# Kernel optimization log

Hardware: AMD Instinct MI355X
Metric: run time of the kernel (lower is better)

Reference implementation:

```python
"""One post-norm (DeepNorm) hybrid decoder layer with two parallel causal token mixers.

The mixers are multi-head latent attention (DeepSeek-V3 style: low-rank q and kv latents plus
a decoupled rotary key) and differential attention (Diff-Transformer style). They read the same
residual-stream input and share ONE combined input projection, whose columns also hold the two
per-channel branch gates. Each branch is projected to D_MODEL, the branches are merged by sigmoid
gates, and ONE output projection follows. Then x <- LayerNorm(alpha*x + mixer(x)) and
x <- LayerNorm(alpha*x + SwiGLU(x)).

Inputs: x (BATCH, SEQ, D_MODEL) float32 and per-layer weights stacked on a leading DEPTH axis.
Output: (BATCH, SEQ, D_MODEL).
"""
import math
import jax, jax.numpy as jnp
from jax import lax
import numpy as np

D_MODEL = 2048
BATCH = 2
SEQ = 4096
DEPTH = 1

MLA_HEADS = 8
MLA_Q_RANK = 512
MLA_KV_RANK = 512
MLA_NOPE_DIM = 128
MLA_ROPE_DIM = 64
MLA_V_DIM = 128
DIFF_HEADS = 8
DIFF_QK_DIM = 64
DIFF_V_DIM = 2 * DIFF_QK_DIM
D_FF = -(-8 * D_MODEL // (3 * 256)) * 256
ROPE_THETA = 10000.0
Q_BLOCK = 128
ALPHA = (2 * DEPTH) ** 0.25
BETA = (8 * DEPTH) ** -0.25
RMS_EPS = 1e-6
SUBLN_EPS = 1e-5
LN_EPS = 1e-5

IN_SIZES = (
    MLA_Q_RANK,
    MLA_KV_RANK,
    MLA_ROPE_DIM,
    DIFF_HEADS * 2 * DIFF_QK_DIM,
    DIFF_HEADS * 2 * DIFF_QK_DIM,
    DIFF_HEADS * DIFF_V_DIM,
    D_MODEL,
    D_MODEL,
)
IN_WIDTH = sum(IN_SIZES)


def _rms_norm(x, g, eps):
    xf = x.astype(jnp.float32)
    y = xf * lax.rsqrt(jnp.mean(xf * xf, axis=-1, keepdims=True) + eps)
    return (y * g.astype(jnp.float32)).astype(x.dtype)


def _layer_norm(x, g, b):
    xf = x.astype(jnp.float32)
    mu = jnp.mean(xf, axis=-1, keepdims=True)
    xc = xf - mu
    var = jnp.mean(xc * xc, axis=-1, keepdims=True)
    y = xc * lax.rsqrt(var + LN_EPS) * g.astype(jnp.float32) + b.astype(jnp.float32)
    return y.astype(x.dtype)


def _rope_tables(seq, dim):
    inv_freq = 1.0 / (ROPE_THETA ** (jnp.arange(0, dim, 2, dtype=jnp.float32) / dim))
    ang = jnp.arange(seq, dtype=jnp.float32)[:, None] * inv_freq[None, :]
    return jnp.cos(ang), jnp.sin(ang)


def _apply_rope(x, cos, sin):
    xf = x.astype(jnp.float32)
    x1, x2 = jnp.split(xf, 2, axis=-1)
    shape = (1, cos.shape[0]) + (1,) * (x.ndim - 3) + (cos.shape[1],)
    c = cos.reshape(shape)
    s = sin.reshape(shape)
    return jnp.concatenate([x1 * c - x2 * s, x2 * c + x1 * s], axis=-1).astype(x.dtype)


def _causal_multimap_attention(q, k, v, coef, scale):
    """q, k: (B, S, H, M, Dk) with M softmax maps per head; v: (B, S, H, Dv); coef: (M,).
    out[t] = sum_{s<=t} (sum_m coef[m] * softmax_s(scale * q_m[t].k_m[s])) v[s].
    Swept over blocks of Q_BLOCK query rows with a causal mask."""
    B, S, H, M, Dk = q.shape
    Dv = v.shape[-1]
    nb = S // Q_BLOCK
    q_blocks = jnp.moveaxis(q.reshape(B, nb, Q_BLOCK, H, M, Dk), 1, 0)
    k_pos = jnp.arange(S)
    coef32 = coef.astype(jnp.float32)

    def block(args):
        qb, i = args
        s = jnp.einsum('bqhmd,bkhmd->bhmqk', qb, k,
                       preferred_element_type=jnp.float32) * scale
        q_pos = i * Q_BLOCK + jnp.arange(Q_BLOCK)
        causal = k_pos[None, :] <= q_pos[:, None]
        s = jnp.where(causal, s, -jnp.inf)
        p = jax.nn.softmax(s, axis=-1)
        w = jnp.einsum('bhmqk,m->bhqk', p, coef32)
        o = jnp.einsum('bhqk,bkhd->bqhd', w.astype(v.dtype), v,
                       preferred_element_type=jnp.float32)
        return o.astype(v.dtype)

    out = lax.map(block, (q_blocks, jnp.arange(nb)))
    return jnp.moveaxis(out, 0, 1).reshape(B, S, H, Dv)


def _mla_branch(c_q, c_kv, k_rope, q_norm_g, w_uq, kv_norm_g, w_ukv, cos, sin):
    B, S, _ = c_q.shape
    q = (_rms_norm(c_q, q_norm_g, RMS_EPS) @ w_uq).reshape(B, S, MLA_HEADS, MLA_NOPE_DIM + MLA_ROPE_DIM)
    q_nope, q_pe = jnp.split(q, [MLA_NOPE_DIM], axis=-1)
    q_pe = _apply_rope(q_pe, cos, sin)
    kv = (_rms_norm(c_kv, kv_norm_g, RMS_EPS) @ w_ukv).reshape(B, S, MLA_HEADS, MLA_NOPE_DIM + MLA_V_DIM)
    k_nope, v = jnp.split(kv, [MLA_NOPE_DIM], axis=-1)
    k_pe = _apply_rope(k_rope, cos, sin)
    k_pe = jnp.broadcast_to(k_pe[:, :, None, :], (B, S, MLA_HEADS, MLA_ROPE_DIM))
    q_full = jnp.concatenate([q_nope, q_pe], axis=-1)[:, :, :, None, :]
    k_full = jnp.concatenate([k_nope, k_pe], axis=-1)[:, :, :, None, :]
    scale = (MLA_NOPE_DIM + MLA_ROPE_DIM) ** -0.5
    out = _causal_multimap_attention(q_full, k_full, v, jnp.ones((1,), jnp.float32), scale)
    return out.reshape(B, S, MLA_HEADS * MLA_V_DIM)


def _diff_branch(dq, dk, dv, lq1, lk1, lq2, lk2, subln_g, lambda_init, cos, sin):
    B, S, _ = dq.shape
    q = _apply_rope(dq.reshape(B, S, DIFF_HEADS, 2, DIFF_QK_DIM), cos, sin)
    k = _apply_rope(dk.reshape(B, S, DIFF_HEADS, 2, DIFF_QK_DIM), cos, sin)
    v = dv.reshape(B, S, DIFF_HEADS, DIFF_V_DIM)
    lam = (jnp.exp(jnp.sum(lq1.astype(jnp.float32) * lk1.astype(jnp.float32)))
           - jnp.exp(jnp.sum(lq2.astype(jnp.float32) * lk2.astype(jnp.float32)))
           + lambda_init)
    coef = jnp.stack([jnp.ones_like(lam), -lam])
    out = _causal_multimap_attention(q, k, v, coef, DIFF_QK_DIM ** -0.5)
    out = _rms_norm(out, subln_g, SUBLN_EPS) * (1.0 - lambda_init)
    return out.reshape(B, S, DIFF_HEADS * DIFF_V_DIM)


def setup_inputs(seed: int = 0) -> dict:
    key = jax.random.key(seed)
    ks = jax.random.split(key, 20)
    f32 = jnp.float32

    def nrm(k, shape, scale):
        return jax.random.normal(k, shape, f32) * scale

    def gain(k, shape):
        return 1.0 + 0.02 * jax.random.normal(k, shape, f32)

    L = DEPTH
    mla_out = MLA_HEADS * MLA_V_DIM
    diff_out = DIFF_HEADS * DIFF_V_DIM
    return {
        'x': jax.random.normal(ks[0], (BATCH, SEQ, D_MODEL), f32),
        'w_in': nrm(ks[1], (L, D_MODEL, IN_WIDTH), D_MODEL ** -0.5),
        'mla_q_norm': gain(ks[2], (L, MLA_Q_RANK)),
        'mla_w_uq': nrm(ks[3], (L, MLA_Q_RANK, MLA_HEADS * (MLA_NOPE_DIM + MLA_ROPE_DIM)), MLA_Q_RANK ** -0.5),
        'mla_kv_norm': gain(ks[4], (L, MLA_KV_RANK)),
        'mla_w_ukv': nrm(ks[5], (L, MLA_KV_RANK, MLA_HEADS * (MLA_NOPE_DIM + MLA_V_DIM)), MLA_KV_RANK ** -0.5),
        'diff_lambda_q1': nrm(ks[6], (L, DIFF_QK_DIM), 0.1),
        'diff_lambda_k1': nrm(ks[7], (L, DIFF_QK_DIM), 0.1),
        'diff_lambda_q2': nrm(ks[8], (L, DIFF_QK_DIM), 0.1),
        'diff_lambda_k2': nrm(ks[9], (L, DIFF_QK_DIM), 0.1),
        'diff_subln': gain(ks[10], (L, DIFF_V_DIM)),
        'w_branch_a': nrm(ks[11], (L, mla_out, D_MODEL), BETA * mla_out ** -0.5),
        'w_branch_b': nrm(ks[12], (L, diff_out, D_MODEL), BETA * diff_out ** -0.5),
        'w_out': nrm(ks[13], (L, D_MODEL, D_MODEL), BETA * D_MODEL ** -0.5),
        'ln1_g': gain(ks[14], (L, D_MODEL)),
        'ln1_b': nrm(ks[15], (L, D_MODEL), 0.02),
        'w_ffn_in': nrm(ks[16], (L, D_MODEL, 2 * D_FF), D_MODEL ** -0.5),
        'w_ffn_down': nrm(ks[17], (L, D_FF, D_MODEL), BETA * D_FF ** -0.5),
        'ln2_g': gain(ks[18], (L, D_MODEL)),
        'ln2_b': nrm(ks[19], (L, D_MODEL), 0.02),
    }


def reference(x, w_in, mla_q_norm, mla_w_uq, mla_kv_norm, mla_w_ukv,
              diff_lambda_q1, diff_lambda_k1, diff_lambda_q2, diff_lambda_k2, diff_subln,
              w_branch_a, w_branch_b, w_out, ln1_g, ln1_b,
              w_ffn_in, w_ffn_down, ln2_g, ln2_b):
    S = x.shape[1]
    cos_a, sin_a = _rope_tables(S, MLA_ROPE_DIM)
    cos_b, sin_b = _rope_tables(S, DIFF_QK_DIM)
    split_at = np.cumsum(IN_SIZES)[:-1].tolist()
    h = x
    for l in range(DEPTH):
        lambda_init = 0.8 - 0.6 * math.exp(-0.3 * l)
        proj = h @ w_in[l]
        c_q, c_kv, k_rope, dq, dk, dv, g_a, g_b = jnp.split(proj, split_at, axis=-1)
        y_a = _mla_branch(c_q, c_kv, k_rope, mla_q_norm[l], mla_w_uq[l],
                          mla_kv_norm[l], mla_w_ukv[l], cos_a, sin_a) @ w_branch_a[l]
        y_b = _diff_branch(dq, dk, dv, diff_lambda_q1[l], diff_lambda_k1[l],
                           diff_lambda_q2[l], diff_lambda_k2[l], diff_subln[l],
                           lambda_init, cos_b, sin_b) @ w_branch_b[l]
        mixed = (jax.nn.sigmoid(g_a) * y_a + jax.nn.sigmoid(g_b) * y_b) @ w_out[l]
        h = _layer_norm(ALPHA * h + mixed, ln1_g[l], ln1_b[l])
        gate, up = jnp.split(h @ w_ffn_in[l], 2, axis=-1)
        ffn = (jax.nn.silu(gate) * up) @ w_ffn_down[l]
        h = _layer_norm(ALPHA * h + ffn, ln2_g[l], ln2_b[l])
    return h
```

## Files before the change

kernel.hip:

```cpp
#include <hip/hip_runtime.h>
#include <hip/hip_cooperative_groups.h>
#include <cstdio>
#include <cstdint>
#include <cmath>
namespace cg = cooperative_groups;

#define LAS __attribute__((address_space(3)))
typedef unsigned short bf16_t;
typedef short bf16x8 __attribute__((ext_vector_type(8)));
typedef float f32x4 __attribute__((ext_vector_type(4)));
typedef float f32x2 __attribute__((ext_vector_type(2)));
typedef float f32x16 __attribute__((ext_vector_type(16)));
typedef unsigned u32x4 __attribute__((ext_vector_type(4)));
typedef unsigned u32x2 __attribute__((ext_vector_type(2)));

constexpr int T = 8192, SEQ = 4096, DM = 2048, DFF = 5632, INW = 8256;
constexpr float ALPHA = 1.189207115002721f;
constexpr float LOG2E = 1.4426950408889634f;
constexpr float QS_MLA = 0.07216878364870322f * LOG2E;
constexpr float QS_DIF = 0.125f * LOG2E;
constexpr int NWAVES = 8, NTHR = 512;
constexpr int LDS_BYTES = 131072 + 64;

constexpr size_t MiB = 1u << 20;
constexpr size_t WS_ROPE = 1 * MiB;
constexpr size_t WS_SSQ = 2 * MiB, WS_SSKV = 2 * MiB + 512 * 1024;
constexpr size_t WS_WIN = 4 * MiB;
constexpr size_t WS_WDV = 33 * MiB;
constexpr size_t WS_WUQ = 37 * MiB;
constexpr size_t WS_WUK = 39 * MiB;
constexpr size_t WS_WUV = 40 * MiB;
constexpr size_t WS_WBA = 41 * MiB, WS_WBB = 45 * MiB;
constexpr size_t WS_WOUT = 49 * MiB;
constexpr size_t WS_WFI = 57 * MiB;
constexpr size_t WS_WFD = 101 * MiB;
constexpr size_t WS_XB = 124 * MiB;
constexpr size_t WS_MLAO = 124 * MiB, WS_DIFO = 140 * MiB;
constexpr size_t WS_H1B = 124 * MiB;
constexpr size_t WS_CQ = 156 * MiB, WS_CKV = 164 * MiB;
constexpr size_t WS_QD = 172 * MiB, WS_KD = 188 * MiB, WS_VDT = 204 * MiB;
constexpr size_t WS_QM = 220 * MiB, WS_KM = 244 * MiB, WS_VMT = 268 * MiB;
constexpr size_t WS_GA = 284 * MiB, WS_GB = 316 * MiB;
constexpr size_t WS_TMP = 172 * MiB;
constexpr size_t WS_MIX = 236 * MiB;
constexpr size_t WS_PRE = 284 * MiB;
constexpr size_t WS_H1 = 172 * MiB;
constexpr size_t WS_ACT = 236 * MiB;
constexpr size_t WS_END = 352 * MiB;

struct Params {
    const float* x; const float* w_in; const float* qn; const float* w_uq; const float* kvn; const float* w_ukv;
    const float* lq1; const float* lk1; const float* lq2; const float* lk2; const float* subln;
    const float* w_ba; const float* w_bb; const float* w_out; const float* ln1g; const float* ln1b;
    const float* w_fi; const float* w_fd; const float* ln2g; const float* ln2b;
    float* out; unsigned char* ws;
    float inv_freq[32];
    int ph_lo, ph_hi;
};

typedef __bf16 bf16x2_t __attribute__((ext_vector_type(2)));
__device__ __forceinline__ unsigned cvt_pk_bf16(float lo, float hi) { f32x2 v = {lo, hi}; bf16x2_t b = __builtin_convertvector(v, bf16x2_t); return __builtin_bit_cast(unsigned, b); }
__device__ __forceinline__ u32x4 pack8(f32x4 a, f32x4 b) { u32x4 w; w.x = cvt_pk_bf16(a[0], a[1]); w.y = cvt_pk_bf16(a[2], a[3]); w.z = cvt_pk_bf16(b[0], b[1]); w.w = cvt_pk_bf16(b[2], b[3]); return w; }
__device__ __forceinline__ void unpack8(u32x4 w, f32x4& a, f32x4& b) {
    a[0] = __uint_as_float(w.x << 16); a[1] = __uint_as_float(w.x & 0xffff0000u); a[2] = __uint_as_float(w.y << 16); a[3] = __uint_as_float(w.y & 0xffff0000u);
    b[0] = __uint_as_float(w.z << 16); b[1] = __uint_as_float(w.z & 0xffff0000u); b[2] = __uint_as_float(w.w << 16); b[3] = __uint_as_float(w.w & 0xffff0000u); }
__device__ __forceinline__ float sigmoidf_(float v) { return __builtin_amdgcn_rcpf(1.0f + __builtin_amdgcn_exp2f(-v * LOG2E)); }
__device__ __forceinline__ f32x4 rope4(f32x4 v, f32x4 cs) { f32x4 o; o[0] = v[0] * cs[0] - v[1] * cs[1]; o[1] = v[1] * cs[0] + v[0] * cs[1]; o[2] = v[2] * cs[2] - v[3] * cs[3]; o[3] = v[3] * cs[2] + v[2] * cs[3]; return o; }

namespace pg8 {
constexpr int BM = 256, BK = 64, HALF = 128, HTB = HALF * BK * 2, STAGE_BYTES = 8 * HTB, NXCD = 8;
__host__ __device__ __forceinline__ int lds_byte(int r, int c) { const int st = (r >> 4) * 2 + (c >> 5), rr = r & 15, cc = c & 31, ob = rr * 64 + cc * 2; return st * 1024 + (ob ^ (((ob >> 9) & 1) << 5)); }
__host__ __device__ __forceinline__ void stage_rc(int b, int& R, int& C) { const int st = b / 1024, sb = b % 1024, swz = sb ^ (((sb >> 9) & 1) << 5); R = (st >> 1) * 16 + swz / 64; C = (st & 1) * 32 + (swz % 64) / 2; }
__host__ __device__ __forceinline__ int perm32(int rho) { const int n = rho >> 4, i = rho & 15; return 8 * (i >> 2) + 4 * n + (i & 3); }

struct Unit { int pm, pn, sel; const char* a; const char* b; };

struct SegOrder {
    const bf16_t *A0, *B0, *A1, *B1, *A2, *B2; int nM0, nN0, nM1, nN1, nM2, nN2; int nwg, G, c, K;
    __device__ __forceinline__ void init(int K_, int G_, int c_) { K = K_; G = G_; c = c_; nwg = nM0 * nN0 + nM1 * nN1 + nM2 * nN2; }
    __device__ __forceinline__ bool next(int i, Unit& u) const {
        const long L = (long)i * G + c; if (L >= nwg) return false;
        int wgid = (int)L; { const int q = nwg / NXCD, r = nwg % NXCD, xcd = wgid % NXCD, off = wgid / NXCD; wgid = (xcd < r ? xcd * (q + 1) : r * (q + 1) + (xcd - r) * q) + off; }
        int nM = nM0, nN = nN0, sel = 0; uintptr_t pa = (uintptr_t)A0, pb = (uintptr_t)B0;
        if (wgid >= nM0 * nN0) { wgid -= nM0 * nN0; nM = nM1; nN = nN1; sel = 1; pa = (uintptr_t)A1; pb = (uintptr_t)B1;
            if (wgid >= nM1 * nN1) { wgid -= nM1 * nN1; nM = nM2; nN = nN2; sel = 2; pa = (uintptr_t)A2; pb = (uintptr_t)B2; } }
        const int nig = 8 * nN, gid = wgid / nig, fm = gid * 8, gsz = (nM - fm) < 8 ? (nM - fm) : 8;
        u.pm = fm + ((wgid % nig) % gsz); u.pn = (wgid % nig) / gsz; u.sel = sel;
        u.a = (const char*)(pa + (size_t)u.pm * BM * K * 2); u.b = (const char*)(pb + (size_t)u.pn * BM * K * 2); return true;
    }
    __device__ __forceinline__ const char* A(const Unit& u) const { return u.a; }
    __device__ __forceinline__ const char* B(const Unit& u) const { return u.b; }
};
struct PairOrder {
    const bf16_t *A0, *B0, *A1, *B1; int nM, nN; int nwg, G, c, K;
    __device__ __forceinline__ void init(int K_, int G_, int c_) { K = K_; G = G_; c = c_; nwg = nM * nN; }
    __device__ __forceinline__ bool next(int i, Unit& u) const {
        const long L = (long)(i >> 1) * G + c; if (L >= nwg) return false;
        int wgid = (int)L; { const int q = nwg / NXCD, r = nwg % NXCD, xcd = wgid % NXCD, off = wgid / NXCD; wgid = (xcd < r ? xcd * (q + 1) : r * (q + 1) + (xcd - r) * q) + off; }
        const int nig = 8 * nN, gid = wgid / nig, fm = gid * 8, gsz = (nM - fm) < 8 ? (nM - fm) : 8;
        u.pm = fm + ((wgid % nig) % gsz); u.pn = (wgid % nig) / gsz; u.sel = i & 1;
// ... 187 lines not shown
                        *(u32x4*)(VMT + ((size_t)(b * 1024 + r) * 4096 + s)) = pack8(v0, v1); } }
            return;
        }
        const int pn = u.pn;
#pragma unroll
        for (int ai = 0; ai < 2; ++ai)
#pragma unroll
            for (int m = 0; m < 4; ++m) { const int r = EPI_ROWS(ai, m), pos = r & 4095;
                const float sc = u.sel == 0 ? rstd512(SSQ, r) * QS_MLA : rstd512(SSKV, r);
#pragma unroll
                for (int bj = 0; bj < 2; ++bj) { f32x4 v0 = acc[ai][bj][m][0], v1 = acc[ai][bj][m][1];
                    if (u.sel == 0 && pn >= 4) { const int c = (pn - 4) * 256 + cl + bj * 128, h = c >> 6, w = c & 63, i0 = w >> 1;
                        const f32x4* rp = (const f32x4*)(ROPE + ((size_t)pos * 32 + i0) * 2);
                        v0 = rope4(v0, rp[0]) * sc; v1 = rope4(v1, rp[1]) * sc;
                        *(u32x4*)(QM + ((size_t)r * 8 + h) * 192 + 128 + w) = pack8(v0, v1);
                    } else { const int c = pn * 256 + cl + bj * 128, h = c >> 7, w = c & 127; bf16_t* dst = u.sel == 0 ? QM : KM;
                        v0 = v0 * sc; v1 = v1 * sc;
                        *(u32x4*)(dst + ((size_t)r * 8 + h) * 192 + w) = pack8(v0, v1); } } }
    }
};

struct EpiP4 {
    static constexpr bool PERM = true;
    const bf16_t *GA, *GB; float* TMP; bf16_t* MIX;
    __device__ __forceinline__ void operator()(AccRef acc, const Unit& u, int wr, int wc, int fr, int fq) const {
        const int row0 = u.pm * 256 + wr * 64 + fr, col0 = u.pn * 256 + wc * 32 + 8 * fq;
#pragma unroll
        for (int ai = 0; ai < 2; ++ai)
#pragma unroll
            for (int m = 0; m < 4; ++m) { const int r = EPI_ROWS(ai, m);
#pragma unroll
                for (int bj = 0; bj < 2; ++bj) { const size_t off = (size_t)r * 2048 + col0 + bj * 128; f32x4 g0, g1;
                    unpack8(*(const u32x4*)((u.sel == 0 ? GA : GB) + off), g0, g1);
                    f32x4 v0 = acc[ai][bj][m][0] * g0, v1 = acc[ai][bj][m][1] * g1;
                    if (u.sel == 0) { *(f32x4*)(TMP + off) = v0; *(f32x4*)(TMP + off + 4) = v1; }
                    else { v0 += *(const f32x4*)(TMP + off); v1 += *(const f32x4*)(TMP + off + 4); *(u32x4*)(MIX + off) = pack8(v0, v1); } } }
    }
};
struct EpiRes {
    static constexpr bool PERM = true;
    const float* BASE; float* OUT;
    __device__ __forceinline__ void operator()(AccRef acc, const Unit& u, int wr, int wc, int fr, int fq) const {
        const int row0 = u.pm * 256 + wr * 64 + fr, col0 = u.pn * 256 + wc * 32 + 8 * fq;
#pragma unroll
        for (int ai = 0; ai < 2; ++ai)
#pragma unroll
            for (int m = 0; m < 4; ++m) { const int r = EPI_ROWS(ai, m);
#pragma unroll
                for (int bj = 0; bj < 2; ++bj) { const size_t off = (size_t)r * 2048 + col0 + bj * 128;
                    const f32x4 b0 = *(const f32x4*)(BASE + off), b1 = *(const f32x4*)(BASE + off + 4);
                    *(f32x4*)(OUT + off) = b0 * ALPHA + acc[ai][bj][m][0]; *(f32x4*)(OUT + off + 4) = b1 * ALPHA + acc[ai][bj][m][1]; } }
    }
};
struct EpiSwiGLU {
    static constexpr bool PERM = true;
    bf16_t* ACT;
    __device__ __forceinline__ void operator()(AccRef acc, const Unit& u, int wr, int wc, int fr, int fq) const {
        const int row0 = u.pm * 256 + wr * 64 + fr, col0 = u.pn * 128 + wc * 32 + 8 * fq;
#pragma unroll
        for (int ai = 0; ai < 2; ++ai)
#pragma unroll
            for (int m = 0; m < 4; ++m) { const int r = EPI_ROWS(ai, m); f32x4 v0, v1;
#pragma unroll
                for (int e = 0; e < 4; ++e) { const float g0 = acc[ai][0][m][0][e], g1 = acc[ai][0][m][1][e];
                    v0[e] = g0 * sigmoidf_(g0) * acc[ai][1][m][0][e]; v1[e] = g1 * sigmoidf_(g1) * acc[ai][1][m][1][e]; }
                *(u32x4*)(ACT + (size_t)r * DFF + col0) = pack8(v0, v1); }
    }
};

__device__ __forceinline__ unsigned f2bf(float f) { unsigned u = __builtin_bit_cast(unsigned, f); return (u + 0x7fffu + ((u >> 16) & 1u)) >> 16; }
__device__ __forceinline__ unsigned pk2(float lo, float hi) { return f2bf(lo) | (f2bf(hi) << 16); }
__device__ __forceinline__ int il64(int j) { return j < 32 ? 2 * j : 2 * (j - 32) + 1; }

__device__ __forceinline__ bf16_t* dst_row(unsigned char* ws, int mat, int c) {
    switch (mat) {
    case 0: {
        bf16_t* W = (bf16_t*)(ws + WS_WIN);
        if (c < 1024) return W + (size_t)c * 2048;
        if (c < 1088) return W + (size_t)(7168 + il64(c - 1024)) * 2048;
        if (c < 3136) { const int c2 = c - 1088; return W + (size_t)(1024 + (c2 & ~63) + il64(c2 & 63)) * 2048; }
        if (c < 4160) return (bf16_t*)(ws + WS_WDV) + (size_t)(c - 3136) * 2048;
        return W + (size_t)(3072 + (c - 4160)) * 2048; }
    case 1: {
        const int h = c / 192, w = c % 192; bf16_t* W = (bf16_t*)(ws + WS_WUQ);
        return w < 128 ? W + (size_t)(h * 128 + w) * 512 : W + (size_t)(1024 + h * 64 + il64(w - 128)) * 512; }
    case 2: {
        const int h = c >> 8, w = c & 255;
        return w < 128 ? (bf16_t*)(ws + WS_WUK) + (size_t)(h * 128 + w) * 512 : (bf16_t*)(ws + WS_WUV) + (size_t)(h * 128 + (w - 128)) * 512; }
    case 3: return (bf16_t*)(ws + WS_WBA) + (size_t)c * 1024;
    case 4: return (bf16_t*)(ws + WS_WBB) + (size_t)c * 1024;
    case 5: return (bf16_t*)(ws + WS_WOUT) + (size_t)c * 2048;
    case 6: {
        const int up = c >= DFF, cc = up ? c - DFF : c; return (bf16_t*)(ws + WS_WFI) + (size_t)((cc >> 7) * 256 + up * 128 + (cc & 127)) * 2048; }
    default: return (bf16_t*)(ws + WS_WFD) + (size_t)c * DFF;
    }
}
__device__ __forceinline__ void transpose_item(const float* W, int N, const float* gain, unsigned char* ws, int mat, LAS float* scr, int item, int lane) {
    const int nblk = N / 32, kb = item / nblk, nb = item % nblk, k0 = 64 * kb, n0 = 32 * nb;
    float tv[32];
    { const float* wp = W + (size_t)(k0 + (lane >> 5)) * N + n0 + (lane & 31);
#pragma unroll
      for (int i = 0; i < 32; ++i) tv[i] = wp[(size_t)(2 * i) * N];
      if (gain) {
#pragma unroll
          for (int i = 0; i < 32; ++i) tv[i] *= gain[k0 + 2 * i + (lane >> 5)]; }
#pragma unroll
      for (int i = 0; i < 32; ++i) scr[(2 * i + (lane >> 5)) * 33 + (lane & 31)] = tv[i]; }
    asm volatile("s_waitcnt lgkmcnt(0)" ::: "memory");
    const int c = lane & 7;
#pragma unroll
    for (int j = 0; j < 4; ++j) { const int n = (lane >> 3) + 8 * j; const LAS float* s = scr + (8 * c) * 33 + n;
        u32x4 o; o.x = pk2(s[0 * 33], s[1 * 33]); o.y = pk2(s[2 * 33], s[3 * 33]); o.z = pk2(s[4 * 33], s[5 * 33]); o.w = pk2(s[6 * 33], s[7 * 33]);
        *(u32x4*)(dst_row(ws, mat, n0 + n) + k0 + 8 * c) = o; }
    asm volatile("s_waitcnt lgkmcnt(0)" ::: "memory");
}
__device__ __forceinline__ void prologue(const Params& p, LAS unsigned char* lds, int tid, int wid, int lane) {
    LAS float* scr = (LAS float*)(lds + wid * 8704);
    const int gw = blockIdx.x * NWAVES + wid, NGW = gridDim.x * NWAVES;
    constexpr int I0 = 32 * 258, I1 = 8 * 48, I2 = 8 * 64, I3 = 16 * 64, I4 = 16 * 64, I5 = 32 * 64, I6 = 32 * 352, I7 = 88 * 64;
    constexpr int NITEMS = I0 + I1 + I2 + I3 + I4 + I5 + I6 + I7;
    for (int it = gw; it < NITEMS; it += NGW) {
        int r = it;
        if (r < I6) { transpose_item(p.w_fi, 2 * DFF, nullptr, p.ws, 6, scr, r, lane); continue; } r -= I6;
        if (r < I0) { transpose_item(p.w_in, INW, nullptr, p.ws, 0, scr, r, lane); continue; } r -= I0;
        if (r < I7) { transpose_item(p.w_fd, DM, nullptr, p.ws, 7, scr, r, lane); continue; } r -= I7;
        if (r < I5) { transpose_item(p.w_out, DM, nullptr, p.ws, 5, scr, r, lane); continue; } r -= I5;
        if (r < I3) { transpose_item(p.w_ba, DM, nullptr, p.ws, 3, scr, r, lane); continue; } r -= I3;
        if (r < I4) { transpose_item(p.w_bb, DM, nullptr, p.ws, 4, scr, r, lane); continue; } r -= I4;
        if (r < I1) { transpose_item(p.w_uq, 1536, p.qn, p.ws, 1, scr, r, lane); continue; } r -= I1;
        transpose_item(p.w_ukv, 2048, p.kvn, p.ws, 2, scr, r, lane);
    }
    const int gt = blockIdx.x * NTHR + tid, NGT = gridDim.x * NTHR;
    { const f32x4* xs = (const f32x4*)p.x; u32x4* xd = (u32x4*)(p.ws + WS_XB);
      for (int i0 = gt; i0 < T * DM / 8; i0 += 4 * NGT) { f32x4 a[4], b[4];
#pragma unroll
          for (int u = 0; u < 4; ++u) { const int i = i0 + u * NGT; a[u] = xs[2 * i]; b[u] = xs[2 * i + 1]; }
#pragma unroll
          for (int u = 0; u < 4; ++u) { const int i = i0 + u * NGT; xd[i] = pack8(a[u], b[u]); } } }
    { float* rt = (float*)(p.ws + WS_ROPE);
      for (int i = gt; i < SEQ * 32; i += NGT) { const int pos = i >> 5, k = i & 31; const float ang = (float)pos * p.inv_freq[k];
          double rev = (double)ang * 0.15915494309189535; rev -= floor(rev); const float rv = (float)rev;
          rt[2 * i] = __builtin_amdgcn_cosf(rv); rt[2 * i + 1] = __builtin_amdgcn_sinf(rv); } }
}

__device__ __forceinline__ float wave_sum(float v) {
#pragma unroll
    for (int o = 1; o < 64; o <<= 1) v += __shfl_xor(v, o);
    return v;
}
template <bool BF> __device__ __forceinline__ void ln_rows(const float* in, const float* g, const float* b, float* outf, bf16_t* outb, int wid, int lane) {
    const int gw = blockIdx.x * NWAVES + wid, NGW = gridDim.x * NWAVES;
    for (int row = gw; row < T; row += NGW) {
        const f32x4* xr = (const f32x4*)(in + (size_t)row * DM) + 2 * lane;
        f32x4 v[8]; float s = 0.f;
#pragma unroll
        for (int j = 0; j < 4; ++j) { v[2 * j] = xr[128 * j]; v[2 * j + 1] = xr[128 * j + 1]; }
#pragma unroll
        for (int j = 0; j < 8; ++j) s += (v[j][0] + v[j][1]) + (v[j][2] + v[j][3]);
        const float mean = wave_sum(s) * (1.f / DM); float s2 = 0.f;
#pragma unroll
        for (int j = 0; j < 8; ++j) { v[j] = v[j] - mean; s2 += (v[j][0] * v[j][0] + v[j][1] * v[j][1]) + (v[j][2] * v[j][2] + v[j][3] * v[j][3]); }
        const float rstd = 1.0f / sqrtf(wave_sum(s2) * (1.f / DM) + 1e-5f);
#pragma unroll
        for (int j = 0; j < 4; ++j) { const int c = 512 * j + 8 * lane;
            const f32x4 g0 = *(const f32x4*)(g + c), g1 = *(const f32x4*)(g + c + 4), b0 = *(const f32x4*)(b + c), b1 = *(const f32x4*)(b + c + 4);
            const f32x4 y0 = v[2 * j] * rstd * g0 + b0, y1 = v[2 * j + 1] * rstd * g1 + b1;
            *(f32x4*)(outf + (size_t)row * DM + c) = y0; *(f32x4*)(outf + (size_t)row * DM + c + 4) = y1;
            if (BF) *(u32x4*)(outb + (size_t)row * DM + c) = pack8(y0, y1); }
    }
}

template <int DQK>
__device__ __forceinline__ void attn_pass(const bf16_t* __restrict__ Qg, int qstride, const bf16_t* __restrict__ Kg, int kstride, const bf16_t* __restrict__ Vt,
                                          int q0, LAS unsigned char* lds, f32x16 (&o)[4], int tid_in, int wid, int lane_in) {
    int tid = tid_in; asm volatile("" : "+v"(tid)); const int lane = tid & 63; (void)lane_in;
    constexpr int KROWB = DQK * 2 + 16, VROWB = 144, KBUF = 64 * KROWB, VBUF = 128 * VROWB, STAGE = KBUF + VBUF;
    constexpr int KCH = DQK / 8, NKL = (64 * KCH) / NTHR, ND = DQK / 16;
    static_assert(2 * STAGE <= LDS_BYTES && (64 * KCH) % NTHR == 0, "attention LDS");
    const int r32 = lane & 31, hi = lane >> 5;
    const int NT = (q0 + 256) >> 6;
    bf16x8 qf[ND];
    { const bf16_t* qrow = Qg + (size_t)(q0 + 32 * wid + r32) * qstride + 8 * hi;
#pragma unroll
      for (int dd = 0; dd < ND; ++dd) qf[dd] = *(const bf16x8*)(qrow + 16 * dd); }
    u32x4 kreg[NKL], vreg[2];
    unsigned kog[NKL], kol[NKL], vog[2], vol[2];
#pragma unroll
    for (int i = 0; i < NKL; ++i) { const int ch = tid + NTHR * i, kr = ch / KCH, kc = ch % KCH; kog[i] = (unsigned)(kr * kstride + kc * 8) * 2u; kol[i] = (unsigned)(kr * KROWB + kc * 16); }
#pragma unroll
    for (int i = 0; i < 2; ++i) { const int ch = tid + NTHR * i; vog[i] = (unsigned)((ch >> 3) * 4096 + (ch & 7) * 8) * 2u; vol[i] = (unsigned)(KBUF + (ch >> 3) * VROWB + (ch & 7) * 16); }
#define ATT_LOAD(j) do { const char* kb_ = (const char*)Kg + (size_t)(64 * (j)) * kstride * 2; const char* vb_ = (const char*)Vt + (size_t)(64 * (j)) * 2; \
        _Pragma("unroll") for (int i = 0; i < NKL; ++i) kreg[i] = *(const u32x4*)(kb_ + kog[i]); \
        _Pragma("unroll") for (int i = 0; i < 2; ++i) vreg[i] = *(const u32x4*)(vb_ + vog[i]); } while (0)
#define ATT_STORE(buf) do { LAS unsigned char* base_ = lds + (buf) * STAGE; \
        _Pragma("unroll") for (int i = 0; i < NKL; ++i) *(LAS u32x4*)(base_ + kol[i]) = kreg[i]; \
        _Pragma("unroll") for (int i = 0; i < 2; ++i) *(LAS u32x4*)(base_ + vol[i]) = vreg[i]; } while (0)
    float mrun = -INFINITY, lrun = 0.f;
#pragma unroll
    for (int d0 = 0; d0 < 4; ++d0)
#pragma unroll
        for (int r = 0; r < 16; ++r) o[d0][r] = 0.f;
    const int prow = ((r32 & ~12) | ((r32 & 4) << 1) | ((r32 & 8) >> 1));
    const int koff = prow * KROWB + 16 * hi, voff = KBUF + r32 * VROWB + 16 * hi;
    const int qg = q0 + 32 * wid + r32, qmaxw = q0 + 32 * wid + 31;
    ATT_LOAD(0); ATT_STORE(0); __syncthreads();
    for (int j = 0; j < NT; ++j) {
        if (j + 1 < NT) ATT_LOAD(j + 1);
        if (64 * j <= qmaxw) {
            LAS unsigned char* base = lds + (j & 1) * STAGE;
            f32x16 s0, s1;
#pragma unroll
            for (int r = 0; r < 16; ++r) { s0[r] = 0.f; s1[r] = 0.f; }
#pragma unroll
            for (int dd = 0; dd < ND; ++dd) {
                const bf16x8 k0 = *(const LAS bf16x8*)(base + koff + 32 * dd), k1 = *(const LAS bf16x8*)(base + koff + 32 * KROWB + 32 * dd);
                s0 = __builtin_amdgcn_mfma_f32_32x32x16_bf16(k0, qf[dd], s0, 0, 0, 0);
                s1 = __builtin_amdgcn_mfma_f32_32x32x16_bf16(k1, qf[dd], s1, 0, 0, 0);
                if ((dd & 3) == 3) __builtin_amdgcn_sched_barrier(0);
            }
            if (j >= NT - 4) { const int kb = 64 * j + 8 * hi;
#pragma unroll
                for (int r = 0; r < 16; ++r) { const int kv = kb + 16 * (r >> 3) + (r & 7); if (kv > qg) s0[r] = -INFINITY; if (kv + 32 > qg) s1[r] = -INFINITY; } }
            float mx = fmaxf(s0[0], s1[0]);
#pragma unroll
            for (int r = 1; r < 16; ++r) mx = fmaxf(mx, fmaxf(s0[r], s1[r]));
            mx = fmaxf(mx, __shfl_xor(mx, 32));
            const float mnew = fmaxf(mrun, mx), al = __builtin_amdgcn_exp2f(mrun - mnew); mrun = mnew;
            float ps = 0.f;
#pragma unroll
            for (int r = 0; r < 16; ++r) { s0[r] = __builtin_amdgcn_exp2f(s0[r] - mnew); s1[r] = __builtin_amdgcn_exp2f(s1[r] - mnew); ps += s0[r] + s1[r]; }
            lrun = lrun * al + ps;
#pragma unroll
            for (int d0 = 0; d0 < 4; ++d0)
#pragma unroll
                for (int r = 0; r < 16; ++r) o[d0][r] *= al;
            bf16x8 pk[4];
            { u32x4 w;
              w.x = cvt_pk_bf16(s0[0], s0[1]); w.y = cvt_pk_bf16(s0[2], s0[3]); w.z = cvt_pk_bf16(s0[4], s0[5]); w.w = cvt_pk_bf16(s0[6], s0[7]); pk[0] = __builtin_bit_cast(bf16x8, w);
              w.x = cvt_pk_bf16(s0[8], s0[9]); w.y = cvt_pk_bf16(s0[10], s0[11]); w.z = cvt_pk_bf16(s0[12], s0[13]); w.w = cvt_pk_bf16(s0[14], s0[15]); pk[1] = __builtin_bit_cast(bf16x8, w);
              w.x = cvt_pk_bf16(s1[0], s1[1]); w.y = cvt_pk_bf16(s1[2], s1[3]); w.z = cvt_pk_bf16(s1[4], s1[5]); w.w = cvt_pk_bf16(s1[6], s1[7]); pk[2] = __builtin_bit_cast(bf16x8, w);
              w.x = cvt_pk_bf16(s1[8], s1[9]); w.y = cvt_pk_bf16(s1[10], s1[11]); w.z = cvt_pk_bf16(s1[12], s1[13]); w.w = cvt_pk_bf16(s1[14], s1[15]); pk[3] = __builtin_bit_cast(bf16x8, w); }
#pragma unroll
            for (int sp = 0; sp < 4; ++sp)
#pragma unroll
                for (int d0 = 0; d0 < 4; ++d0) {
                    const bf16x8 vf = *(const LAS bf16x8*)(base + voff + d0 * 32 * VROWB + 32 * sp);
                    o[d0] = __builtin_amdgcn_mfma_f32_32x32x16_bf16(vf, pk[sp], o[d0], 0, 0, 0);
                    if (d0 == 3) __builtin_amdgcn_sched_barrier(0);
                }
        }
        if (j + 1 < NT) ATT_STORE((j + 1) & 1);
        __syncthreads();
    }
    lrun += __shfl_xor(lrun, 32);
    const float rl = 1.0f / lrun;
#pragma unroll
    for (int d0 = 0; d0 < 4; ++d0)
#pragma unroll
        for (int r = 0; r < 16; ++r) o[d0][r] *= rl;
#undef ATT_LOAD
#undef ATT_STORE
}
__device__ __forceinline__ void attn_store(const f32x16 (&o)[4], bf16_t* orow, int hi) {
#pragma unroll
    for (int d0 = 0; d0 < 4; ++d0)
#pragma unroll
        for (int g = 0; g < 4; ++g) { u32x2 w; w.x = cvt_pk_bf16(o[d0][4 * g], o[d0][4 * g + 1]); w.y = cvt_pk_bf16(o[d0][4 * g + 2], o[d0][4 * g + 3]);
            *(u32x2*)(orow + 32 * d0 + 8 * g + 4 * hi) = w; }
}
__device__ __forceinline__ void attention_phase(const Params& p, LAS unsigned char* lds, int tid, int wid, int lane) {
    const bf16_t* QM = (const bf16_t*)(p.ws + WS_QM); const bf16_t* KM = (const bf16_t*)(p.ws + WS_KM); const bf16_t* VMT = (const bf16_t*)(p.ws + WS_VMT);
    const bf16_t* QD = (const bf16_t*)(p.ws + WS_QD); const bf16_t* KD = (const bf16_t*)(p.ws + WS_KD); const bf16_t* VDT = (const bf16_t*)(p.ws + WS_VDT);
    bf16_t* MLAO = (bf16_t*)(p.ws + WS_MLAO); bf16_t* DIFO = (bf16_t*)(p.ws + WS_DIFO);
    const int r32 = lane & 31, hi = lane >> 5;
    for (int u = blockIdx.x; u < 256; u += gridDim.x) {
        const int bh = u >> 4, b = bh >> 3, h = bh & 7, qbm = u & 15, qbd = 15 - qbm;
        f32x16 o[4];
#ifndef ATTMASK
#define ATTMASK 3
#endif
        if (ATTMASK & 1) {
            const int q0 = qbm * 256;
            attn_pass<192>(QM + (size_t)b * SEQ * 1536 + h * 192, 1536, KM + (size_t)b * SEQ * 1536 + h * 192, 1536, VMT + (size_t)(b * 1024 + h * 128) * 4096, q0, lds, o, tid, wid, lane);
            attn_store(o, MLAO + (size_t)(b * SEQ + q0 + 32 * wid + r32) * 1024 + h * 128, hi);
        }
        if (ATTMASK & 2) {
            const int q0 = qbd * 256; unsigned o1p[4][8];
            attn_pass<64>(QD + (size_t)b * SEQ * 1024 + h * 128, 1024, KD + (size_t)b * SEQ * 1024 + h * 128, 1024, VDT + (size_t)(b * 1024 + h * 128) * 4096, q0, lds, o, tid, wid, lane);
#pragma unroll
            for (int d0 = 0; d0 < 4; ++d0)
#pragma unroll
                for (int r = 0; r < 8; ++r) o1p[d0][r] = cvt_pk_bf16(o[d0][2 * r], o[d0][2 * r + 1]);
            attn_pass<64>(QD + (size_t)b * SEQ * 1024 + h * 128 + 64, 1024, KD + (size_t)b * SEQ * 1024 + h * 128 + 64, 1024, VDT + (size_t)(b * 1024 + h * 128) * 4096, q0, lds, o, tid, wid, lane);
            const float lam = expf(wave_sum(p.lq1[lane] * p.lk1[lane])) - expf(wave_sum(p.lq2[lane] * p.lk2[lane])) + 0.2f;
            float ss = 0.f;
#pragma unroll
            for (int d0 = 0; d0 < 4; ++d0)
#pragma unroll
                for (int r = 0; r < 16; ++r) { const unsigned w = o1p[d0][r >> 1]; const float a1 = (r & 1) ? __uint_as_float(w & 0xffff0000u) : __uint_as_float(w << 16); const float v = a1 - lam * o[d0][r]; o[d0][r] = v; ss += v * v; }
            ss += __shfl_xor(ss, 32);
            const float rs = __builtin_amdgcn_rsqf(ss * (1.0f / 128.0f) + 1e-5f) * 0.8f;
#pragma unroll
// ... 119 lines not shown

__global__ void __launch_bounds__(NTHR, 2) fwd_megakernel(Params p) {
    extern __shared__ __attribute__((aligned(16))) unsigned char lds_raw[];
    LAS unsigned char* lds = (LAS unsigned char*)lds_raw;
    cg::grid_group grid = cg::this_grid();
    volatile LAS unsigned* bst = (volatile LAS unsigned*)(lds + 131072);
    if (threadIdx.x == 0) { bst[0] = 0u; bst[1] = 0u; }
    __syncthreads();
    XcdBarrier bar = xcd_barrier_post((unsigned*)p.ws, bst);
#define GRID_SYNC() xcd_barrier(bar)
    if (p.ph_hi - p.ph_lo > 1) grid.sync();
#define IN(k) (p.ph_lo <= (k) && (k) < p.ph_hi)
    const int tid = threadIdx.x, lane = tid & 63, wid = __builtin_amdgcn_readfirstlane(tid >> 6);
    const int G = gridDim.x, c = blockIdx.x;
    unsigned char* ws = p.ws;
    bf16_t* XB = (bf16_t*)(ws + WS_XB);
    const float* ROPE = (const float*)(ws + WS_ROPE);

    if IN(0) prologue(p, lds, tid, wid, lane);
    if (IN(0) && IN(1)) GRID_SYNC();
    if IN(1) {
        pg8::SegOrder S; S.A0 = XB; S.B0 = (const bf16_t*)(ws + WS_WIN); S.nM0 = 32; S.nN0 = 28;
        S.A1 = (const bf16_t*)(ws + WS_WDV); S.B1 = XB; S.nM1 = 4; S.nN1 = 32; S.A2 = nullptr; S.B2 = nullptr; S.nM2 = 0; S.nN2 = 0; S.init(2048, G, c);
        EpiP1 E{(bf16_t*)(ws + WS_CQ), (bf16_t*)(ws + WS_CKV), (bf16_t*)(ws + WS_QD), (bf16_t*)(ws + WS_KD), (bf16_t*)(ws + WS_VDT), (bf16_t*)(ws + WS_GA), (bf16_t*)(ws + WS_GB),
                (bf16_t*)(ws + WS_KM), (float*)(ws + WS_SSQ), (float*)(ws + WS_SSKV), ROPE};
        pg8::gemm_phase(lds, S, E);
    }
    if (IN(1) && IN(2)) GRID_SYNC();
    if IN(2) {
        krope_phase(p, lds, tid, wid, lane);
        pg8::SegOrder S; S.A0 = (const bf16_t*)(ws + WS_CQ); S.B0 = (const bf16_t*)(ws + WS_WUQ); S.nM0 = 32; S.nN0 = 6;
        S.A1 = (const bf16_t*)(ws + WS_CKV); S.B1 = (const bf16_t*)(ws + WS_WUK); S.nM1 = 32; S.nN1 = 4;
        S.A2 = (const bf16_t*)(ws + WS_WUV); S.B2 = (const bf16_t*)(ws + WS_CKV); S.nM2 = 4; S.nN2 = 32; S.init(512, G, c);
        EpiP2 E{(bf16_t*)(ws + WS_QM), (bf16_t*)(ws + WS_KM), (bf16_t*)(ws + WS_VMT), (const float*)(ws + WS_SSQ), (const float*)(ws + WS_SSKV), ROPE};
        pg8::gemm_phase(lds, S, E);
    }
    if (IN(2) && IN(3)) GRID_SYNC();
    if IN(3) attention_phase(p, lds, tid, wid, lane);
    if (IN(3) && IN(4)) GRID_SYNC();
    if IN(4) {
        pg8::PairOrder S; S.A0 = (const bf16_t*)(ws + WS_MLAO); S.B0 = (const bf16_t*)(ws + WS_WBA); S.A1 = (const bf16_t*)(ws + WS_DIFO); S.B1 = (const bf16_t*)(ws + WS_WBB);
        S.nM = 32; S.nN = 8; S.init(1024, G, c);
        EpiP4 E{(const bf16_t*)(ws + WS_GA), (const bf16_t*)(ws + WS_GB), (float*)(ws + WS_TMP), (bf16_t*)(ws + WS_MIX)};
        pg8::gemm_phase(lds, S, E);
    }
    if (IN(4) && IN(5)) GRID_SYNC();
    if IN(5) {
        pg8::SegOrder S; S.A0 = (const bf16_t*)(ws + WS_MIX); S.B0 = (const bf16_t*)(ws + WS_WOUT); S.nM0 = 32; S.nN0 = 8;
        S.A1 = S.B1 = S.A2 = S.B2 = nullptr; S.nM1 = S.nN1 = S.nM2 = S.nN2 = 0; S.init(2048, G, c);
        EpiRes E{p.x, (float*)(ws + WS_PRE)};
        pg8::gemm_phase(lds, S, E);
    }
    if (IN(5) && IN(6)) GRID_SYNC();
    if IN(6) ln_rows<true>((const float*)(ws + WS_PRE), p.ln1g, p.ln1b, (float*)(ws + WS_H1), (bf16_t*)(ws + WS_H1B), wid, lane);
    if (IN(6) && IN(7)) GRID_SYNC();
    if IN(7) {
        pg8::SegOrder S; S.A0 = (const bf16_t*)(ws + WS_H1B); S.B0 = (const bf16_t*)(ws + WS_WFI); S.nM0 = 32; S.nN0 = 44;
        S.A1 = S.B1 = S.A2 = S.B2 = nullptr; S.nM1 = S.nN1 = S.nM2 = S.nN2 = 0; S.init(2048, G, c);
        EpiSwiGLU E{(bf16_t*)(ws + WS_ACT)};
        pg8::gemm_phase(lds, S, E);
    }
    if (IN(7) && IN(8)) GRID_SYNC();
    if IN(8) {
        pg8::SegOrder S; S.A0 = (const bf16_t*)(ws + WS_ACT); S.B0 = (const bf16_t*)(ws + WS_WFD); S.nM0 = 32; S.nN0 = 8;
        S.A1 = S.B1 = S.A2 = S.B2 = nullptr; S.nM1 = S.nN1 = S.nM2 = S.nN2 = 0; S.init(DFF, G, c);
        EpiRes E{(const float*)(ws + WS_H1), (float*)(ws + WS_H1)};
        pg8::gemm_phase(lds, S, E);
    }
    if (IN(8) && IN(9)) GRID_SYNC();
    if IN(9) ln_rows<false>((const float*)(ws + WS_H1), p.ln2g, p.ln2b, p.out, nullptr, wid, lane);
}

extern "C" void kernel_launch(void* const* d_in, const int* in_sizes, int n_in, void* d_out, int out_size, void* d_ws, size_t ws_size, hipStream_t stream) {
    static int grid_blocks = 0;
    if (grid_blocks == 0) {
        if (n_in != 20 || in_sizes[0] != T * DM || out_size != T * DM || ws_size < WS_END) { fprintf(stderr, "kernel_launch: unexpected shapes (n_in %d, in0 %d, out %d, ws %zu)\n", n_in, n_in > 0 ? in_sizes[0] : -1, out_size, ws_size); grid_blocks = -1; return; }
        int dev = 0, cus = 0, per_cu = 0;
        (void)hipGetDevice(&dev);
        (void)hipDeviceGetAttribute(&cus, hipDeviceAttributeMultiprocessorCount, dev);
        if (hipFuncSetAttribute((const void*)fwd_megakernel, hipFuncAttributeMaxDynamicSharedMemorySize, LDS_BYTES) != hipSuccess) { fprintf(stderr, "kernel_launch: hipFuncSetAttribute failed\n"); grid_blocks = -1; return; }
        if (hipOccupancyMaxActiveBlocksPerMultiprocessor(&per_cu, (const void*)fwd_megakernel, NTHR, LDS_BYTES) != hipSuccess || per_cu < 1) { fprintf(stderr, "kernel_launch: occupancy query failed (%d)\n", per_cu); (void)hipGetLastError(); per_cu = 1; }
        grid_blocks = cus * (per_cu > 1 ? 1 : per_cu);
        if (grid_blocks > 256) grid_blocks = 256;
    }
    if (grid_blocks < 0) return;
    Params p{};
    p.x = (const float*)d_in[0]; p.w_in = (const float*)d_in[1]; p.qn = (const float*)d_in[2]; p.w_uq = (const float*)d_in[3]; p.kvn = (const float*)d_in[4]; p.w_ukv = (const float*)d_in[5];
    p.lq1 = (const float*)d_in[6]; p.lk1 = (const float*)d_in[7]; p.lq2 = (const float*)d_in[8]; p.lk2 = (const float*)d_in[9]; p.subln = (const float*)d_in[10];
    p.w_ba = (const float*)d_in[11]; p.w_bb = (const float*)d_in[12]; p.w_out = (const float*)d_in[13]; p.ln1g = (const float*)d_in[14]; p.ln1b = (const float*)d_in[15];
    p.w_fi = (const float*)d_in[16]; p.w_fd = (const float*)d_in[17]; p.ln2g = (const float*)d_in[18]; p.ln2b = (const float*)d_in[19];
    p.out = (float*)d_out; p.ws = (unsigned char*)d_ws;
    for (int i = 0; i < 32; ++i) p.inv_freq[i] = 1.0f / powf(10000.0f, (float)(2 * i) / 64.0f);
    if (hipMemsetAsync(d_ws, 0, 16384, stream) != hipSuccess) { fprintf(stderr, "kernel_launch: memset failed\n"); return; }
#ifndef MK_LAUNCHES
#define MK_LAUNCHES 1
#endif
    for (int li = 0; li < MK_LAUNCHES; ++li) {
        p.ph_lo = (MK_LAUNCHES == 1) ? 0 : li; p.ph_hi = (MK_LAUNCHES == 1) ? 10 : li + 1;
        void* args[] = {&p};
        hipError_t e = hipLaunchCooperativeKernel((const void*)fwd_megakernel, dim3(grid_blocks), dim3(NTHR), args, LDS_BYTES, stream);
        if (e != hipSuccess) { fprintf(stderr, "cooperative launch failed: %s (grid %d)\n", hipGetErrorString(e), grid_blocks); break; }
    }
}
```

Measured before the change: 1.398 ms.

## Fuse LN1 into FFN-down epilogue, defer w_fd transpose, lazy softmax rescale

The first LayerNorm now stores only per-row mean/rstd instead of a full fp32 copy, and the FFN-down epilogue reapplies the normalization from the pre-norm buffer. This saves one fp32 activation write and read. The w_fd weight transpose moves from the prologue into otherwise idle blocks during the FFN-in GEMM tail. Attention skips rescaling the output accumulators unless the running max grows by more than 8 (log2 domain), and uses explicit MFMA/LDS-read interleaving via sched_group_barrier. The lazy rescale accepts larger unnormalized values, and the epilogue does extra loads of gamma, beta and stats.

```diff
diff --git a/kernel.hip b/kernel.hip
--- a/kernel.hip
+++ b/kernel.hip
@@ -45,7 +45,7 @@
 constexpr size_t WS_MIX = 236 * MiB;
 constexpr size_t WS_PRE = 284 * MiB;
 constexpr size_t WS_H1 = 172 * MiB;
-constexpr size_t WS_ACT = 236 * MiB;
+constexpr size_t WS_ACT = 172 * MiB;
 constexpr size_t WS_END = 352 * MiB;
 
 struct Params {
@@ -339,6 +339,25 @@
                     *(f32x4*)(OUT + off) = b0 * ALPHA + acc[ai][bj][m][0]; *(f32x4*)(OUT + off + 4) = b1 * ALPHA + acc[ai][bj][m][1]; } }
     }
 };
+struct EpiResLn {
+    static constexpr bool PERM = true;
+    float* PRE; const float* STATS; const float* G; const float* B;
+    __device__ __forceinline__ void operator()(AccRef acc, const Unit& u, int wr, int wc, int fr, int fq) const {
+        const int row0 = u.pm * 256 + wr * 64 + fr, col0 = u.pn * 256 + wc * 32 + 8 * fq;
+        f32x4 g[2][2], b[2][2];
+#pragma unroll
+        for (int bj = 0; bj < 2; ++bj) { g[bj][0] = *(const f32x4*)(G + col0 + bj * 128); g[bj][1] = *(const f32x4*)(G + col0 + bj * 128 + 4); b[bj][0] = *(const f32x4*)(B + col0 + bj * 128); b[bj][1] = *(const f32x4*)(B + col0 + bj * 128 + 4); }
+#pragma unroll
+        for (int ai = 0; ai < 2; ++ai)
+#pragma unroll
+            for (int m = 0; m < 4; ++m) { const int r = EPI_ROWS(ai, m); const f32x2 st = *(const f32x2*)(STATS + 2 * (size_t)r);
+#pragma unroll
+                for (int bj = 0; bj < 2; ++bj) { const size_t off = (size_t)r * 2048 + col0 + bj * 128;
+                    const f32x4 p0 = *(const f32x4*)(PRE + off), p1 = *(const f32x4*)(PRE + off + 4);
+                    const f32x4 h0 = (p0 - st[0]) * st[1] * g[bj][0] + b[bj][0], h1 = (p1 - st[0]) * st[1] * g[bj][1] + b[bj][1];
+                    *(f32x4*)(PRE + off) = h0 * ALPHA + acc[ai][bj][m][0]; *(f32x4*)(PRE + off + 4) = h1 * ALPHA + acc[ai][bj][m][1]; } }
+    }
+};
 struct EpiSwiGLU {
     static constexpr bool PERM = true;
     bf16_t* ACT;
@@ -405,12 +424,11 @@
     LAS float* scr = (LAS float*)(lds + wid * 8704);
     const int gw = blockIdx.x * NWAVES + wid, NGW = gridDim.x * NWAVES;
     constexpr int I0 = 32 * 258, I1 = 8 * 48, I2 = 8 * 64, I3 = 16 * 64, I4 = 16 * 64, I5 = 32 * 64, I6 = 32 * 352, I7 = 88 * 64;
-    constexpr int NITEMS = I0 + I1 + I2 + I3 + I4 + I5 + I6 + I7;
+    constexpr int NITEMS = I0 + I1 + I2 + I3 + I4 + I5 + I6;
     for (int it = gw; it < NITEMS; it += NGW) {
         int r = it;
         if (r < I6) { transpose_item(p.w_fi, 2 * DFF, nullptr, p.ws, 6, scr, r, lane); continue; } r -= I6;
         if (r < I0) { transpose_item(p.w_in, INW, nullptr, p.ws, 0, scr, r, lane); continue; } r -= I0;
-        if (r < I7) { transpose_item(p.w_fd, DM, nullptr, p.ws, 7, scr, r, lane); continue; } r -= I7;
         if (r < I5) { transpose_item(p.w_out, DM, nullptr, p.ws, 5, scr, r, lane); continue; } r -= I5;
         if (r < I3) { transpose_item(p.w_ba, DM, nullptr, p.ws, 3, scr, r, lane); continue; } r -= I3;
         if (r < I4) { transpose_item(p.w_bb, DM, nullptr, p.ws, 4, scr, r, lane); continue; } r -= I4;
@@ -452,8 +470,9 @@
         for (int j = 0; j < 4; ++j) { const int c = 512 * j + 8 * lane;
             const f32x4 g0 = *(const f32x4*)(g + c), g1 = *(const f32x4*)(g + c + 4), b0 = *(const f32x4*)(b + c), b1 = *(const f32x4*)(b + c + 4);
             const f32x4 y0 = v[2 * j] * rstd * g0 + b0, y1 = v[2 * j + 1] * rstd * g1 + b1;
-            *(f32x4*)(outf + (size_t)row * DM + c) = y0; *(f32x4*)(outf + (size_t)row * DM + c + 4) = y1;
-            if (BF) *(u32x4*)(outb + (size_t)row * DM + c) = pack8(y0, y1); }
+            if (BF) *(u32x4*)(outb + (size_t)row * DM + c) = pack8(y0, y1);
+            else { *(f32x4*)(outf + (size_t)row * DM + c) = y0; *(f32x4*)(outf + (size_t)row * DM + c + 4) = y1; } }
+        if (BF && lane == 0) { outf[2 * row] = mean; outf[2 * row + 1] = rstd; }
     }
 }
 
@@ -503,8 +522,12 @@
                 const bf16x8 k0 = *(const LAS bf16x8*)(base + koff + 32 * dd), k1 = *(const LAS bf16x8*)(base + koff + 32 * KROWB + 32 * dd);
                 s0 = __builtin_amdgcn_mfma_f32_32x32x16_bf16(k0, qf[dd], s0, 0, 0, 0);
                 s1 = __builtin_amdgcn_mfma_f32_32x32x16_bf16(k1, qf[dd], s1, 0, 0, 0);
-                if ((dd & 3) == 3) __builtin_amdgcn_sched_barrier(0);
             }
+            __builtin_amdgcn_sched_group_barrier(0x100, 2, 0);
+#pragma unroll
+            for (int dd = 0; dd < ND - 1; ++dd) { __builtin_amdgcn_sched_group_barrier(0x100, 2, 0); __builtin_amdgcn_sched_group_barrier(0x008, 2, 0); }
+            __builtin_amdgcn_sched_group_barrier(0x008, 2, 0);
+            __builtin_amdgcn_sched_barrier(0);
             if (j >= NT - 4) { const int kb = 64 * j + 8 * hi;
 #pragma unroll
                 for (int r = 0; r < 16; ++r) { const int kv = kb + 16 * (r >> 3) + (r & 7); if (kv > qg) s0[r] = -INFINITY; if (kv + 32 > qg) s1[r] = -INFINITY; } }
@@ -512,15 +535,17 @@
 #pragma unroll
             for (int r = 1; r < 16; ++r) mx = fmaxf(mx, fmaxf(s0[r], s1[r]));
             mx = fmaxf(mx, __shfl_xor(mx, 32));
-            const float mnew = fmaxf(mrun, mx), al = __builtin_amdgcn_exp2f(mrun - mnew); mrun = mnew;
+            if (__any(mx > mrun + 8.0f)) {
+                const float mnew = fmaxf(mrun, mx), al = __builtin_amdgcn_exp2f(mrun - mnew); mrun = mnew; lrun *= al;
+#pragma unroll
+                for (int d0 = 0; d0 < 4; ++d0)
+#pragma unroll
+                    for (int r = 0; r < 16; ++r) o[d0][r] *= al;
+            }
             float ps = 0.f;
 #pragma unroll
-            for (int r = 0; r < 16; ++r) { s0[r] = __builtin_amdgcn_exp2f(s0[r] - mnew); s1[r] = __builtin_amdgcn_exp2f(s1[r] - mnew); ps += s0[r] + s1[r]; }
-            lrun = lrun * al + ps;
-#pragma unroll
-            for (int d0 = 0; d0 < 4; ++d0)
-#pragma unroll
-                for (int r = 0; r < 16; ++r) o[d0][r] *= al;
+            for (int r = 0; r < 16; ++r) { s0[r] = __builtin_amdgcn_exp2f(s0[r] - mrun); s1[r] = __builtin_amdgcn_exp2f(s1[r] - mrun); ps += s0[r] + s1[r]; }
+            lrun += ps;
             bf16x8 pk[4];
             { u32x4 w;
               w.x = cvt_pk_bf16(s0[0], s0[1]); w.y = cvt_pk_bf16(s0[2], s0[3]); w.z = cvt_pk_bf16(s0[4], s0[5]); w.w = cvt_pk_bf16(s0[6], s0[7]); pk[0] = __builtin_bit_cast(bf16x8, w);
@@ -533,8 +558,12 @@
                 for (int d0 = 0; d0 < 4; ++d0) {
                     const bf16x8 vf = *(const LAS bf16x8*)(base + voff + d0 * 32 * VROWB + 32 * sp);
                     o[d0] = __builtin_amdgcn_mfma_f32_32x32x16_bf16(vf, pk[sp], o[d0], 0, 0, 0);
-                    if (d0 == 3) __builtin_amdgcn_sched_barrier(0);
                 }
+            __builtin_amdgcn_sched_group_barrier(0x100, 2, 0);
+#pragma unroll
+            for (int i = 0; i < 14; ++i) { __builtin_amdgcn_sched_group_barrier(0x008, 1, 0); __builtin_amdgcn_sched_group_barrier(0x100, 1, 0); }
+            __builtin_amdgcn_sched_group_barrier(0x008, 2, 0);
+            __builtin_amdgcn_sched_barrier(0);
         }
         if (j + 1 < NT) ATT_STORE((j + 1) & 1);
         __syncthreads();
@@ -760,23 +789,26 @@
         pg8::gemm_phase(lds, S, E);
     }
     if (IN(5) && IN(6)) GRID_SYNC();
-    if IN(6) ln_rows<true>((const float*)(ws + WS_PRE), p.ln1g, p.ln1b, (float*)(ws + WS_H1), (bf16_t*)(ws + WS_H1B), wid, lane);
+    if IN(6) ln_rows<true>((const float*)(ws + WS_PRE), p.ln1g, p.ln1b, (float*)(ws + WS_SSQ), (bf16_t*)(ws + WS_H1B), wid, lane);
     if (IN(6) && IN(7)) GRID_SYNC();
     if IN(7) {
         pg8::SegOrder S; S.A0 = (const bf16_t*)(ws + WS_H1B); S.B0 = (const bf16_t*)(ws + WS_WFI); S.nM0 = 32; S.nN0 = 44;
         S.A1 = S.B1 = S.A2 = S.B2 = nullptr; S.nM1 = S.nN1 = S.nM2 = S.nN2 = 0; S.init(2048, G, c);
         EpiSwiGLU E{(bf16_t*)(ws + WS_ACT)};
         pg8::gemm_phase(lds, S, E);
+        { const int nfull = S.nwg % G, nidle = (nfull == 0) ? G : G - nfull, me = (nfull == 0) ? c : c - nfull;
+          if (me >= 0) { LAS float* scr = (LAS float*)(lds + wid * 8704);
+              for (int it = me * NWAVES + wid; it < 88 * 64; it += nidle * NWAVES) transpose_item(p.w_fd, DM, nullptr, p.ws, 7, scr, it, lane); } }
     }
     if (IN(7) && IN(8)) GRID_SYNC();
     if IN(8) {
         pg8::SegOrder S; S.A0 = (const bf16_t*)(ws + WS_ACT); S.B0 = (const bf16_t*)(ws + WS_WFD); S.nM0 = 32; S.nN0 = 8;
         S.A1 = S.B1 = S.A2 = S.B2 = nullptr; S.nM1 = S.nN1 = S.nM2 = S.nN2 = 0; S.init(DFF, G, c);
-        EpiRes E{(const float*)(ws + WS_H1), (float*)(ws + WS_H1)};
+        EpiResLn E{(float*)(ws + WS_PRE), (const float*)(ws + WS_SSQ), p.ln1g, p.ln1b};
         pg8::gemm_phase(lds, S, E);
     }
     if (IN(8) && IN(9)) GRID_SYNC();
-    if IN(9) ln_rows<false>((const float*)(ws + WS_H1), p.ln2g, p.ln2b, p.out, nullptr, wid, lane);
+    if IN(9) ln_rows<false>((const float*)(ws + WS_PRE), p.ln2g, p.ln2b, p.out, nullptr, wid, lane);
 }
 
 extern "C" void kernel_launch(void* const* d_in, const int* in_sizes, int n_in, void* d_out, int out_size, void* d_ws, size_t ws_size, hipStream_t stream) {
```

New measurement: 1.365 ms. -2.4%, faster.
